# Kernel optimization log

Hardware: AMD Instinct MI355X
Metric: run time of the kernel (lower is better)

The kernel has to match this reference:

```python
"""One inference step (DEPTH layers) of a hybrid decoder with parallel gated token mixers.

Per layer (sandwich RMSNorm around every sub-layer, Conformer-style macaron FFNs):
  x = x + 0.5 * RMSNorm_post(SwiGLU_1(RMSNorm_pre(x)))
  h = RMSNorm(x); u = h @ W_in  (single combined projection, columns partitioned as
      [A_b | A_c | A_x | B_x | B_gate | gate_A | gate_B])
      branch A (short gated conv): yA = W_outA( A_b * dwconv3( A_c * A_x ) )
      branch B (Griffin recurrent block): yB = W_outB( gelu(B_gate) * RG-LRU( dwconv4(B_x) ) )
      m = (sigmoid(gate_A) * yA + sigmoid(gate_B) * yB) @ W_o
  x = x + RMSNorm_post(m)
  x = x + 0.5 * RMSNorm_post(SwiGLU_2(RMSNorm_pre(x)))
16 learned meta tokens are prepended to every prompt sequence and dropped from y_prompt.

Inputs:
  x_prompt      (BATCH, SEQ, D_MODEL)
  x_sample      (DEC_BATCH, DEC_SEQ, D_MODEL)
  state_conv_a  (DEPTH, DEC_BATCH, CONV_A_W-1, D_CONV)  last rows of A_c*A_x (conv-A input)
  state_conv_b  (DEPTH, DEC_BATCH, CONV_B_W-1, D_RNN)   last rows of B_x (conv-B input)
  state_rglru   (DEPTH, DEC_BATCH, D_RNN)               RG-LRU hidden state
  meta_tokens   (N_META, D_MODEL), then per-layer weights with leading DEPTH axis.
Output tuple:
  (y_prompt (BATCH, SEQ, D_MODEL),
   y_sample (DEC_BATCH, DEC_SEQ, D_MODEL),
   new_conv_a_prompt (DEPTH, BATCH, CONV_A_W-1, D_CONV),
   new_conv_b_prompt (DEPTH, BATCH, CONV_B_W-1, D_RNN),
   new_rglru_prompt  (DEPTH, BATCH, D_RNN),
   new_conv_a_sample (DEPTH, DEC_BATCH, CONV_A_W-1, D_CONV),
   new_conv_b_sample (DEPTH, DEC_BATCH, CONV_B_W-1, D_RNN),
   new_rglru_sample  (DEPTH, DEC_BATCH, D_RNN))
"""
import jax, jax.numpy as jnp
from jax import lax

D_MODEL = 1024
BATCH = 8
SEQ = 2048
DEPTH = 1
DEC_BATCH = 128
DEC_SEQ = 1

N_META = 16
D_CONV = D_MODEL
CONV_A_W = 3
D_RNN = D_MODEL
N_RNN_HEADS = 16
RNN_HEAD_DIM = D_RNN // N_RNN_HEADS
CONV_B_W = 4
RG_C = 8.0
D_FF = 2816
D_IN = 3 * D_CONV + 2 * D_RNN + 2 * D_MODEL
EPS = 1e-6


def _rmsnorm(x, g):
    xf = x.astype(jnp.float32)
    y = xf * lax.rsqrt(jnp.mean(xf * xf, axis=-1, keepdims=True) + EPS) * g.astype(jnp.float32)
    return y.astype(x.dtype)


def _swiglu(x, w_gate, w_up, w_down):
    return (jax.nn.silu(x @ w_gate) * (x @ w_up)) @ w_down


def _causal_dwconv(x, buf, w):
    T = x.shape[1]
    K = w.shape[0]
    xp = jnp.concatenate([buf.astype(x.dtype), x], axis=1)
    y = xp[:, 0:T] * w[0]
    for k in range(1, K):
        y = y + xp[:, k:k + T] * w[k]
    return y, xp[:, xp.shape[1] - (K - 1):]


def _rglru(x, h0, w_r, b_r, w_i, b_i, lam):
    Bsz, T, _ = x.shape
    xh = x.reshape(Bsz, T, N_RNN_HEADS, RNN_HEAD_DIM)
    r = jax.nn.sigmoid((jnp.einsum('bthi,hij->bthj', xh, w_r).reshape(Bsz, T, D_RNN) + b_r).astype(jnp.float32))
    i = jax.nn.sigmoid((jnp.einsum('bthi,hij->bthj', xh, w_i).reshape(Bsz, T, D_RNN) + b_i).astype(jnp.float32))
    log_a = -RG_C * r * jax.nn.softplus(-lam.astype(jnp.float32))
    a = jnp.exp(log_a)
    u = jnp.sqrt(-jnp.expm1(2.0 * log_a)) * (i * x.astype(jnp.float32))

    def step(h, au):
        a_t, u_t = au
        h = a_t * h + u_t
        return h, h

    h_last, hs = lax.scan(step, h0, (jnp.swapaxes(a, 0, 1), jnp.swapaxes(u, 0, 1)))
    return jnp.swapaxes(hs, 0, 1).astype(x.dtype), h_last


def _mixer(h, buf_a, buf_b, h0, p):
    u = h @ p['w_in']
    idx = [D_CONV, 2 * D_CONV, 3 * D_CONV, 3 * D_CONV + D_RNN,
           3 * D_CONV + 2 * D_RNN, 3 * D_CONV + 2 * D_RNN + D_MODEL]
    a_b, a_c, a_x, b_x, b_gate, g_a, g_b = jnp.split(u, idx, axis=-1)
    conv_a, new_buf_a = _causal_dwconv(a_c * a_x, buf_a, p['conv_a_w'])
    y_a = (a_b * conv_a) @ p['w_out_a']
    conv_b, new_buf_b = _causal_dwconv(b_x, buf_b, p['conv_b_w'])
    conv_b = conv_b + p['conv_b_b']
    rg, h_last = _rglru(conv_b, h0, p['w_rg_r'], p['b_rg_r'], p['w_rg_i'], p['b_rg_i'], p['rg_lambda'])
    y_b = (jax.nn.gelu(b_gate, approximate=True) * rg) @ p['w_out_b']
    merged = jax.nn.sigmoid(g_a) * y_a + jax.nn.sigmoid(g_b) * y_b
    return merged @ p['w_o'], new_buf_a, new_buf_b, h_last


def _layer(x, buf_a, buf_b, h0, p):
    x = x + 0.5 * _rmsnorm(_swiglu(_rmsnorm(x, p['g_ffn1_pre']), p['w_ffn1_gate'], p['w_ffn1_up'], p['w_ffn1_down']), p['g_ffn1_post'])
    m, nba, nbb, hl = _mixer(_rmsnorm(x, p['g_mix_pre']), buf_a, buf_b, h0, p)
    x = x + _rmsnorm(m, p['g_mix_post'])
    x = x + 0.5 * _rmsnorm(_swiglu(_rmsnorm(x, p['g_ffn2_pre']), p['w_ffn2_gate'], p['w_ffn2_up'], p['w_ffn2_down']), p['g_ffn2_post'])
    return x, nba, nbb, hl


def setup_inputs(seed: int = 0) -> dict:
    key = jax.random.key(seed)
    ks = iter(jax.random.split(key, 40))
    f32 = jnp.float32

    def nrm(shape, scale):
        return jax.random.normal(next(ks), shape, f32) * scale

    def gain(shape):
        return 1.0 + 0.05 * jax.random.normal(next(ks), shape, f32)

    L = DEPTH
    ac = jax.random.uniform(next(ks), (L, D_RNN), f32, 0.9, 0.999)
    a0 = ac ** (1.0 / RG_C)
    lam = jnp.log(a0) - jnp.log1p(-a0)
    return {
        'x_prompt': nrm((BATCH, SEQ, D_MODEL), 1.0),
        'x_sample': nrm((DEC_BATCH, DEC_SEQ, D_MODEL), 1.0),
        'state_conv_a': nrm((L, DEC_BATCH, CONV_A_W - 1, D_CONV), 1.0),
        'state_conv_b': nrm((L, DEC_BATCH, CONV_B_W - 1, D_RNN), 1.0),
        'state_rglru': nrm((L, DEC_BATCH, D_RNN), 0.5),
        'meta_tokens': nrm((N_META, D_MODEL), 1.0),
        'g_ffn1_pre': gain((L, D_MODEL)),
        'g_ffn1_post': gain((L, D_MODEL)),
        'w_ffn1_gate': nrm((L, D_MODEL, D_FF), D_MODEL ** -0.5),
        'w_ffn1_up': nrm((L, D_MODEL, D_FF), D_MODEL ** -0.5),
        'w_ffn1_down': nrm((L, D_FF, D_MODEL), D_FF ** -0.5),
        'g_mix_pre': gain((L, D_MODEL)),
        'g_mix_post': gain((L, D_MODEL)),
        'w_in': nrm((L, D_MODEL, D_IN), D_MODEL ** -0.5),
        'conv_a_w': nrm((L, CONV_A_W, D_CONV), CONV_A_W ** -0.5),
        'w_out_a': nrm((L, D_CONV, D_MODEL), D_CONV ** -0.5),
        'conv_b_w': nrm((L, CONV_B_W, D_RNN), CONV_B_W ** -0.5),
        'conv_b_b': nrm((L, D_RNN), 0.02),
        'w_rg_r': nrm((L, N_RNN_HEADS, RNN_HEAD_DIM, RNN_HEAD_DIM), RNN_HEAD_DIM ** -0.5),
        'b_rg_r': nrm((L, D_RNN), 0.02),
        'w_rg_i': nrm((L, N_RNN_HEADS, RNN_HEAD_DIM, RNN_HEAD_DIM), RNN_HEAD_DIM ** -0.5),
        'b_rg_i': nrm((L, D_RNN), 0.02),
        'rg_lambda': lam,
        'w_out_b': nrm((L, D_RNN, D_MODEL), D_RNN ** -0.5),
        'w_o': nrm((L, D_MODEL, D_MODEL), D_MODEL ** -0.5),
        'g_ffn2_pre': gain((L, D_MODEL)),
        'g_ffn2_post': gain((L, D_MODEL)),
        'w_ffn2_gate': nrm((L, D_MODEL, D_FF), D_MODEL ** -0.5),
        'w_ffn2_up': nrm((L, D_MODEL, D_FF), D_MODEL ** -0.5),
        'w_ffn2_down': nrm((L, D_FF, D_MODEL), D_FF ** -0.5),
    }


def reference(x_prompt, x_sample, state_conv_a, state_conv_b, state_rglru, meta_tokens,
              g_ffn1_pre, g_ffn1_post, w_ffn1_gate, w_ffn1_up, w_ffn1_down,
              g_mix_pre, g_mix_post, w_in, conv_a_w, w_out_a, conv_b_w, conv_b_b,
              w_rg_r, b_rg_r, w_rg_i, b_rg_i, rg_lambda, w_out_b, w_o,
              g_ffn2_pre, g_ffn2_post, w_ffn2_gate, w_ffn2_up, w_ffn2_down):
    Bp = x_prompt.shape[0]
    meta = jnp.broadcast_to(meta_tokens.astype(x_prompt.dtype)[None], (Bp, N_META, D_MODEL))
    xp = jnp.concatenate([meta, x_prompt], axis=1)
    xs = x_sample
    pa, pb, ph, sa, sb, sh = [], [], [], [], [], []
    for l in range(DEPTH):
        p = {
            'g_ffn1_pre': g_ffn1_pre[l], 'g_ffn1_post': g_ffn1_post[l],
            'w_ffn1_gate': w_ffn1_gate[l], 'w_ffn1_up': w_ffn1_up[l], 'w_ffn1_down': w_ffn1_down[l],
            'g_mix_pre': g_mix_pre[l], 'g_mix_post': g_mix_post[l], 'w_in': w_in[l],
            'conv_a_w': conv_a_w[l], 'w_out_a': w_out_a[l], 'conv_b_w': conv_b_w[l], 'conv_b_b': conv_b_b[l],
            'w_rg_r': w_rg_r[l], 'b_rg_r': b_rg_r[l], 'w_rg_i': w_rg_i[l], 'b_rg_i': b_rg_i[l],
            'rg_lambda': rg_lambda[l], 'w_out_b': w_out_b[l], 'w_o': w_o[l],
            'g_ffn2_pre': g_ffn2_pre[l], 'g_ffn2_post': g_ffn2_post[l],
            'w_ffn2_gate': w_ffn2_gate[l], 'w_ffn2_up': w_ffn2_up[l], 'w_ffn2_down': w_ffn2_down[l],
        }
        za = jnp.zeros((Bp, CONV_A_W - 1, D_CONV), xp.dtype)
        zb = jnp.zeros((Bp, CONV_B_W - 1, D_RNN), xp.dtype)
        zh = jnp.zeros((Bp, D_RNN), jnp.float32)
        xp, nba, nbb, nh = _layer(xp, za, zb, zh, p)
        pa.append(nba.astype(state_conv_a.dtype))
        pb.append(nbb.astype(state_conv_b.dtype))
        ph.append(nh.astype(state_rglru.dtype))
        xs, nba, nbb, nh = _layer(xs, state_conv_a[l], state_conv_b[l], state_rglru[l].astype(jnp.float32), p)
        sa.append(nba.astype(state_conv_a.dtype))
        sb.append(nbb.astype(state_conv_b.dtype))
        sh.append(nh.astype(state_rglru.dtype))
    y_prompt = xp[:, N_META:]
    y_sample = xs
    return (y_prompt, y_sample, jnp.stack(pa), jnp.stack(pb), jnp.stack(ph), jnp.stack(sa), jnp.stack(sb), jnp.stack(sh))
```

## Files before the change

### kernel.hip

```cpp
#include <hip/hip_runtime.h>
#include <hip/hip_cooperative_groups.h>
#include <cstdio>
namespace cg = cooperative_groups;

#ifndef REP_MASK
#define REP_MASK 0
#endif
#ifndef SINGLE_LAUNCH
#define SINGLE_LAUNCH 1
#endif

#define LAS __attribute__((address_space(3)))
typedef unsigned short bf16_t;
typedef short bf16x8 __attribute__((ext_vector_type(8)));
typedef float f32x4 __attribute__((ext_vector_type(4)));
typedef unsigned u32x4 __attribute__((ext_vector_type(4)));
typedef unsigned u32x2 __attribute__((ext_vector_type(2)));

constexpr int D = 1024, DFF = 2816, DIN = 7168;
constexpr int NB = 8, SEQ = 2048, NMETA = 16, TP = SEQ + NMETA;
constexpr int MP = NB * TP;
constexpr int NS = 128;
constexpr int M = MP + NS;
constexpr int CHUNK = 48, NCH = TP / CHUNK;
// ... 177 lines not shown
    bf16_t* O; size_t zO; float* P; int nz;
    __device__ __forceinline__ void operator()(const f32x4 (&acc)[2][2][4][2], const Unit& u, int wr, int wc, int fr, int fq) const {
        const int col0 = u.pn * BM + wc * 32 + 8 * fq;
        if (u.part < 0) {
            const int row0 = u.pm * BM + wr * 64 + fr; bf16_t* base = O + (size_t)u.z * zO;
#pragma unroll
            for (int ai = 0; ai < 2; ++ai)
#pragma unroll
                for (int m = 0; m < 4; ++m) { bf16_t* rowp = base + (size_t)(row0 + ai * HALF + m * 16) * D + col0;
#pragma unroll
                    for (int bj = 0; bj < 2; ++bj) { const f32x4 v0 = acc[ai][bj][m][0], v1 = acc[ai][bj][m][1];
                        u32x4 w; w.x = cvt_pk_bf16(v0[0], v0[1]); w.y = cvt_pk_bf16(v0[2], v0[3]); w.z = cvt_pk_bf16(v1[0], v1[1]); w.w = cvt_pk_bf16(v1[2], v1[3]);
                        *(u32x4*)(rowp + bj * HALF) = w; } }
        } else {
            const int row0 = wr * 64 + fr; float* base = P + (size_t)(u.part * nz + u.z) * (BM * D);
#pragma unroll
            for (int ai = 0; ai < 2; ++ai)
#pragma unroll
                for (int m = 0; m < 4; ++m) { float* rowp = base + (size_t)(row0 + ai * HALF + m * 16) * D + col0;
#pragma unroll
                    for (int bj = 0; bj < 2; ++bj) { *(f32x4*)(rowp + bj * HALF) = acc[ai][bj][m][0]; *(f32x4*)(rowp + bj * HALF + 4) = acc[ai][bj][m][1]; } }
        }
    }
};
struct EpiGU {
    static constexpr bool PERM = true;
    bf16_t* O; bool dry;
    __device__ __forceinline__ void operator()(const f32x4 (&acc)[2][2][4][2], const Unit& u, int wr, int wc, int fr, int fq) const {
        if (dry) return;
        const int row0 = u.pm * BM + wr * 64 + fr, col0 = u.pn * HALF + wc * 32 + 8 * fq;
#pragma unroll
        for (int ai = 0; ai < 2; ++ai)
#pragma unroll
            for (int m = 0; m < 4; ++m) { bf16_t* rowp = O + (size_t)(row0 + ai * HALF + m * 16) * DFF + col0;
                float v[8];
#pragma unroll
                for (int n = 0; n < 2; ++n)
#pragma unroll
                    for (int j = 0; j < 4; ++j) { const float gt = acc[ai][0][m][n][j], up = acc[ai][1][m][n][j]; v[n * 4 + j] = gt * sigm(gt) * up; }
                u32x4 w; w.x = cvt_pk_bf16(v[0], v[1]); w.y = cvt_pk_bf16(v[2], v[3]); w.z = cvt_pk_bf16(v[4], v[5]); w.w = cvt_pk_bf16(v[6], v[7]);
                *(u32x4*)rowp = w; }
    }
};
struct EpiIN {
    static constexpr bool PERM = true;
    bf16_t* U;
    __device__ __forceinline__ void operator()(const f32x4 (&acc)[2][2][4][2], const Unit& u, int wr, int wc, int fr, int fq) const {
        const int row0 = u.pm * BM + wr * 64 + fr;
        if (u.pn >= 4 && u.pn < 12) {
            const int col0 = (u.pn - 4) * HALF + wc * 32 + 8 * fq; bf16_t* base = U + 2 * SLOT;
#pragma unroll
            for (int ai = 0; ai < 2; ++ai)
#pragma unroll
                for (int m = 0; m < 4; ++m) { bf16_t* rowp = base + (size_t)(row0 + ai * HALF + m * 16) * D + col0;
                    const f32x4 v0 = acc[ai][0][m][0] * acc[ai][1][m][0], v1 = acc[ai][0][m][1] * acc[ai][1][m][1];
                    u32x4 w; w.x = cvt_pk_bf16(v0[0], v0[1]); w.y = cvt_pk_bf16(v0[2], v0[3]); w.z = cvt_pk_bf16(v1[0], v1[1]); w.w = cvt_pk_bf16(v1[2], v1[3]);
                    *(u32x4*)rowp = w; }
        } else {
            int slot, ct; if (u.pn < 4) { slot = 0; ct = u.pn; } else { const int sg = (u.pn - 12) >> 2; slot = sg == 0 ? 3 : (sg == 1 ? 1 : sg + 2); ct = (u.pn - 12) & 3; }
            const int col0 = ct * BM + wc * 32 + 8 * fq; bf16_t* base = U + (size_t)slot * SLOT;
#pragma unroll
            for (int ai = 0; ai < 2; ++ai)
#pragma unroll
                for (int m = 0; m < 4; ++m) { bf16_t* rowp = base + (size_t)(row0 + ai * HALF + m * 16) * D + col0;
#pragma unroll
                    for (int bj = 0; bj < 2; ++bj) { const f32x4 v0 = acc[ai][bj][m][0], v1 = acc[ai][bj][m][1];
                        u32x4 w; w.x = cvt_pk_bf16(v0[0], v0[1]); w.y = cvt_pk_bf16(v0[2], v0[3]); w.z = cvt_pk_bf16(v1[0], v1[1]); w.w = cvt_pk_bf16(v1[2], v1[3]);
                        *(u32x4*)(rowp + bj * HALF) = w; } }
        }
    }
};
}

__device__ __forceinline__ int conv_map(int mode, int n) {
    if (mode == 0) return n;
    if (mode == 1) return 256 * (n >> 7) + (n & 127);
    if (mode == 2) return 256 * (n >> 7) + 128 + (n & 127);
    const int seg = n >> 10, j = n & 1023;
    if (seg == 0) return j;
    if (seg == 1) return 1024 + 256 * (j >> 7) + (j & 127);
    if (seg == 2) return 1024 + 256 * (j >> 7) + 128 + (j & 127);
    return 3072 + (seg - 3) * 1024 + j;
}
__device__ __forceinline__ void conv_tile(const float* __restrict__ src, int K, int N, bf16_t* __restrict__ dst, int mode, int tile, LAS float* sl, int tid, const float* __restrict__ gk) {
    const int ntn = N >> 6; const int tk = tile / ntn, tn = tile - tk * ntn; const int k0 = tk * 64, n0 = tn * 64;
#pragma unroll
    for (int q = 0; q < 2; ++q) { const int kr = (tid >> 4) + 32 * q; const f32x4 v = *(const f32x4*)(src + (size_t)(k0 + kr) * N + n0 + (tid & 15) * 4);
        LAS float* d = sl + kr * 65 + (tid & 15) * 4; d[0] = v[0]; d[1] = v[1]; d[2] = v[2]; d[3] = v[3]; }
    __syncthreads();
    const int n = tid >> 3, ko = (tid & 7) * 8;
    float f[8];
#pragma unroll
    for (int i = 0; i < 8; ++i) f[i] = sl[(ko + i) * 65 + n];
    if (gk) {
        const f32x4 g0 = *(const f32x4*)(gk + k0 + ko), g1 = *(const f32x4*)(gk + k0 + ko + 4);
#pragma unroll
        for (int i = 0; i < 4; ++i) { f[i] *= g0[i]; f[4 + i] *= g1[i]; }
    }
    u32x4 w; w.x = cvt_pk_bf16(f[0], f[1]); w.y = cvt_pk_bf16(f[2], f[3]); w.z = cvt_pk_bf16(f[4], f[5]); w.w = cvt_pk_bf16(f[6], f[7]);
    *(u32x4*)(dst + (size_t)conv_map(mode, n0 + n) * K + k0 + ko) = w;
    __syncthreads();
}
template <int II, int K, int N, int MODE, int GI>
__device__ __forceinline__ void conv_mat(const Params& p, size_t dst, LAS unsigned char* lds, int tid) {
    constexpr int ntiles = (K >> 6) * (N >> 6);
    for (int t = blockIdx.x; t < ntiles; t += gridDim.x) conv_tile(p.in[II], K, N, (bf16_t*)(p.ws + dst), MODE, t, (LAS float*)lds, tid, GI >= 0 ? p.in[GI >= 0 ? GI : 0] : nullptr);
}
__device__ __forceinline__ void convert_set0(const Params& p, LAS unsigned char* lds, int tid) {
    conv_mat<8, 1024, 2816, 1, 6>(p, WS_WGU, lds, tid);
    conv_mat<9, 1024, 2816, 2, 6>(p, WS_WGU, lds, tid);
    conv_mat<10, 2816, 1024, 0, -1>(p, WS_WD, lds, tid);
    conv_mat<13, 1024, 7168, 3, 11>(p, WS_WIN, lds, tid);
    conv_mat<15, 1024, 1024, 0, -1>(p, WS_WOAB, lds, tid);
    conv_mat<23, 1024, 1024, 0, -1>(p, WS_WOAB + (size_t)1024 * 1024 * 2, lds, tid);
    conv_mat<24, 1024, 1024, 0, -1>(p, WS_WO, lds, tid);
}
__device__ __forceinline__ void convert_set1(const Params& p, LAS unsigned char* lds, int tid) {
    conv_mat<27, 1024, 2816, 1, 25>(p, WS_WGU, lds, tid);
    conv_mat<28, 1024, 2816, 2, 25>(p, WS_WGU, lds, tid);
    conv_mat<29, 2816, 1024, 0, -1>(p, WS_WD, lds, tid);
}

__device__ __forceinline__ void norm_phase(const Params& p, int mode, int tid, bool dry, int nsplit) {
    const int lane = tid & 63, gw = blockIdx.x * 8 + (tid >> 6), nw = gridDim.x * 8;
    const float* gpost = mode == 1 ? p.in[7] : (mode == 2 ? p.in[12] : p.in[26]);
    const float cc = mode == 2 ? 1.0f : 0.5f;
    const bf16_t* Yb = (const bf16_t*)(p.ws + WS_Y); const float* PY = (const float*)(p.ws + WS_PY); bf16_t* H = (bf16_t*)(p.ws + WS_H); float* SC = (float*)(p.ws + WS_SC);
    for (int r = gw; r < M; r += nw) {
        f32x4 xv[4];
        if (mode == 0) {
            const float* xin = x0row(p, r);
#pragma unroll
            for (int q = 0; q < 4; ++q) xv[q] = *(const f32x4*)(xin + lane * 4 + 256 * q);
        } else {
            const float sc = SC[r];
#pragma unroll
            for (int q = 0; q < 4; ++q) { const u32x2 w = *(const u32x2*)(H + (size_t)r * D + lane * 4 + 256 * q); xv[q] = (f32x4){bflo(w.x), bfhi(w.x), bflo(w.y), bfhi(w.y)} * sc; }
            f32x4 yv[4]; float ss = 0.f;
            if (r < MAINR) {
#pragma unroll
                for (int q = 0; q < 4; ++q) { const u32x2 w = *(const u32x2*)(Yb + (size_t)r * D + lane * 4 + 256 * q); yv[q] = (f32x4){bflo(w.x), bfhi(w.x), bflo(w.y), bfhi(w.y)}; }
            } else {
#pragma unroll
                for (int q = 0; q < 4; ++q) yv[q] = (f32x4){0.f, 0.f, 0.f, 0.f};
                for (int ks = 0; ks < nsplit; ++ks) {
#pragma unroll
                    for (int q = 0; q < 4; ++q) yv[q] += *(const f32x4*)(PY + ((size_t)ks * 256 + (r - MAINR)) * D + lane * 4 + 256 * q);
                }
            }
#pragma unroll
            for (int q = 0; q < 4; ++q) ss += yv[q][0] * yv[q][0] + yv[q][1] * yv[q][1] + yv[q][2] * yv[q][2] + yv[q][3] * yv[q][3];
            ss = wave_sum(ss, lane);
            const float rs = cc * rsqrtf(ss * (1.0f / D) + EPS);
#pragma unroll
            for (int q = 0; q < 4; ++q) xv[q] += yv[q] * rs * *(const f32x4*)(gpost + lane * 4 + 256 * q);
        }
        if (mode == 3) {
            float* xo;
            if (r >= MP) xo = p.out + O_YS + (size_t)(r - MP) * D;
            else { const int b = r / TP, t = r - b * TP; if (t < NMETA) continue; xo = p.out + O_YP + ((size_t)b * SEQ + (t - NMETA)) * D; }
#pragma unroll
            for (int q = 0; q < 4; ++q) *(f32x4*)(xo + lane * 4 + 256 * q) = xv[q];
        } else {
            float ss = 0.f;
#pragma unroll
            for (int q = 0; q < 4; ++q) ss += xv[q][0] * xv[q][0] + xv[q][1] * xv[q][1] + xv[q][2] * xv[q][2] + xv[q][3] * xv[q][3];
            ss = wave_sum(ss, lane);
            const float ms = ss * (1.0f / D) + EPS; const float rs = rsqrtf(ms);
            if (!dry) {
#pragma unroll
                for (int q = 0; q < 4; ++q) { const f32x4 hv = xv[q] * rs; u32x2 w; w.x = cvt_pk_bf16(hv[0], hv[1]); w.y = cvt_pk_bf16(hv[2], hv[3]);
                    *(u32x2*)(H + (size_t)r * D + lane * 4 + 256 * q) = w; }
                if (lane == 0) SC[r] = ms * rs;
            }
        }
    }
}

constexpr int WL_BYTES = 11264;
__device__ __forceinline__ void scan_item(const Params& p, int b, int j, int h, LAS unsigned char* wl, const LAS unsigned char* wlds, int lane, bool dry) {
    bf16_t* U = (bf16_t*)(p.ws + WS_U);
    const bf16_t* bx = U + 3 * SLOT; bf16_t* bg = U + 1 * SLOT; bf16_t* pp = (bf16_t*)p.out;
    float* summ = (float*)(p.ws + WS_SUMM);
    const int c = h * 64 + lane, fr = lane & 15, fq = lane >> 4;
    const size_t row0 = (size_t)b * TP + (size_t)j * CHUNK;
    const LAS unsigned char* wq = wlds + fr * 144 + fq * 16;
    float brv[4], biv[4], lcv[4];
#pragma unroll
    for (int nt = 0; nt < 4; ++nt) { const int ch = h * 64 + nt * 16 + fr; brv[nt] = p.in[19][ch]; biv[nt] = p.in[21][ch]; lcv[nt] = -8.0f * log1pf(expf(-p.in[22][ch])); }
    const float w0 = p.in[16][c], w1 = p.in[16][D + c], w2 = p.in[16][2 * D + c], w3 = p.in[16][3 * D + c], cbias = p.in[17][c];
    float xm3 = 0.f, xm2 = 0.f, xm1 = 0.f;
    if (j > 0) { xm3 = bf2f(bx[(row0 - 3) * D + c]); xm2 = bf2f(bx[(row0 - 2) * D + c]); xm1 = bf2f(bx[(row0 - 1) * D + c]); }
    float hh = 0.f, ap = 1.f;
    LAS unsigned short* cbT = (LAS unsigned short*)wl;
    LAS float* xu = (LAS float*)(wl + 2304);
    LAS float* aS = (LAS float*)(wl + 2304 + 4352);
    bf16_t xr[16], gr[16], xn[16];
#pragma unroll
    for (int tt = 0; tt < 16; ++tt) xr[tt] = bx[(row0 + tt) * D + c];
#pragma unroll
    for (int g = 0; g < 3; ++g) {
        const size_t r0 = row0 + (size_t)g * 16;
#pragma unroll
// ... 51 lines not shown
        const bf16_t* wt = (const bf16_t*)(p.ws + WS_WRG);
#pragma unroll
        for (int q = 0; q < 2; ++q) { const int e = tid + q * 512, g = e >> 9, jrow = (e >> 3) & 63, pc = e & 7;
            *(LAS u32x4*)(wlds + g * 9216 + jrow * 144 + pc * 16) = *(const u32x4*)(wt + (size_t)g * 65536 + (size_t)(h * 64 + jrow) * 64 + pc * 8); }
    }
    __syncthreads();
    const int nbh = gridDim.x >> 4;
    for (int it = (blockIdx.x >> 4) * 8 + wid; it < NB * NCH; it += nbh * 8) scan_item(p, it / NCH, it % NCH, h, wl, wlds, lane, dry);
    __syncthreads();
}
__device__ __forceinline__ void fix_phase(const Params& p, LAS unsigned char* lds, int tid, bool dry) {
    bf16_t* zb = (bf16_t*)(p.ws + WS_U) + 1 * SLOT; const bf16_t* pp = (const bf16_t*)p.out;
    const float* summ = (const float*)(p.ws + WS_SUMM);
    LAS float* cs = (LAS float*)lds;
    for (int it = blockIdx.x; it < NB * (NCH - 1); it += gridDim.x) {
        const int b = it / (NCH - 1), j = it % (NCH - 1) + 1;
#pragma unroll
        for (int cq = 0; cq < 2; ++cq) {
            const int c = tid + cq * 512; const float* sp = summ + ((size_t)b * NCH * D + c) * 2; float hh = 0.f;
            for (int i0 = 0; i0 < j; i0 += 16) {
                float va[16], vh[16];
#pragma unroll
                for (int k = 0; k < 16; ++k) { if (i0 + k < j) { const float2 v = *(const float2*)(sp + (size_t)(i0 + k) * D * 2); va[k] = v.x; vh[k] = v.y; } else { va[k] = 1.f; vh[k] = 0.f; } }
#pragma unroll
                for (int k = 0; k < 16; ++k) hh = va[k] * hh + vh[k];
            }
            cs[c] = hh;
            if (j == NCH - 1) { const float2 v = *(const float2*)(sp + (size_t)j * D * 2); p.out[O_RGP + (size_t)b * D + c] = v.x * hh + v.y; }
        }
        __syncthreads();
        const size_t row0 = (size_t)b * TP + (size_t)j * CHUNK;
#pragma unroll 4
        for (int q = 0; q < CHUNK * 128 / 512; ++q) {
            const int e = tid + q * 512, tt = e >> 7, vc = e & 127; const size_t o = (row0 + tt) * D + vc * 8;
            const u32x4 zq = *(const u32x4*)(zb + o), pq = *(const u32x4*)(pp + o);
            const f32x4 c0 = *(const LAS f32x4*)(cs + vc * 8), c1 = *(const LAS f32x4*)(cs + vc * 8 + 4);
            u32x4 w;
            w.x = cvt_pk_bf16(bflo(zq.x) + bflo(pq.x) * c0[0], bfhi(zq.x) + bfhi(pq.x) * c0[1]); w.y = cvt_pk_bf16(bflo(zq.y) + bflo(pq.y) * c0[2], bfhi(zq.y) + bfhi(pq.y) * c0[3]);
            w.z = cvt_pk_bf16(bflo(zq.z) + bflo(pq.z) * c1[0], bfhi(zq.z) + bfhi(pq.z) * c1[1]); w.w = cvt_pk_bf16(bflo(zq.w) + bflo(pq.w) * c1[2], bfhi(zq.w) + bfhi(pq.w) * c1[3]);
            if (!dry) *(u32x4*)(zb + o) = w;
        }
        __syncthreads();
    }
}
__device__ __forceinline__ void za_phase(const Params& p, int tid, bool dry) {
    bf16_t* U = (bf16_t*)(p.ws + WS_U); bf16_t* ab = U; const bf16_t* ca = U + 2 * SLOT;
    const float* cw = p.in[14];
    for (int idx = blockIdx.x * 512 + tid; idx < NB * 129 * 128; idx += gridDim.x * 512) {
        const int vc = idx & 127, tb = (idx >> 7) % 129, b = idx / (128 * 129); const int c0 = vc * 8;
        float w[3][8];
#pragma unroll
        for (int k = 0; k < 3; ++k) { const f32x4 a = *(const f32x4*)(cw + k * D + c0), bq = *(const f32x4*)(cw + k * D + c0 + 4);
#pragma unroll
            for (int e = 0; e < 4; ++e) { w[k][e] = a[e]; w[k][4 + e] = bq[e]; } }
        const size_t r0 = (size_t)b * TP + (size_t)tb * 16;
        float p2[8], p1[8];
        if (tb > 0) { const u32x4 q2 = *(const u32x4*)(ca + (r0 - 2) * D + c0), q1 = *(const u32x4*)(ca + (r0 - 1) * D + c0);
#pragma unroll
            for (int e = 0; e < 4; ++e) { p2[2 * e] = bflo(q2[e]); p2[2 * e + 1] = bfhi(q2[e]); p1[2 * e] = bflo(q1[e]); p1[2 * e + 1] = bfhi(q1[e]); } }
        else {
#pragma unroll
            for (int e = 0; e < 8; ++e) { p2[e] = 0.f; p1[e] = 0.f; } }
#pragma unroll 4
        for (int tt = 0; tt < 16; ++tt) {
            const u32x4 qc = *(const u32x4*)(ca + (r0 + tt) * D + c0), qa = *(const u32x4*)(ab + (r0 + tt) * D + c0);
            float cv[8], av[8], zv[8];
#pragma unroll
            for (int e = 0; e < 4; ++e) { cv[2 * e] = bflo(qc[e]); cv[2 * e + 1] = bfhi(qc[e]); av[2 * e] = bflo(qa[e]); av[2 * e + 1] = bfhi(qa[e]); }
#pragma unroll
            for (int e = 0; e < 8; ++e) { zv[e] = av[e] * (w[0][e] * p2[e] + w[1][e] * p1[e] + w[2][e] * cv[e]); p2[e] = p1[e]; p1[e] = cv[e]; }
            u32x4 o; o.x = cvt_pk_bf16(zv[0], zv[1]); o.y = cvt_pk_bf16(zv[2], zv[3]); o.z = cvt_pk_bf16(zv[4], zv[5]); o.w = cvt_pk_bf16(zv[6], zv[7]);
            if (!dry) *(u32x4*)(ab + (r0 + tt) * D + c0) = o;
        }
        if (tb == 128) {
            float* o2 = p.out + O_CAP + ((size_t)b * 2 + 0) * D + c0; float* o1 = p.out + O_CAP + ((size_t)b * 2 + 1) * D + c0;
            *(f32x4*)o2 = (f32x4){p2[0], p2[1], p2[2], p2[3]}; *(f32x4*)(o2 + 4) = (f32x4){p2[4], p2[5], p2[6], p2[7]};
            *(f32x4*)o1 = (f32x4){p1[0], p1[1], p1[2], p1[3]}; *(f32x4*)(o1 + 4) = (f32x4){p1[4], p1[5], p1[6], p1[7]};
        }
    }
}
__device__ __forceinline__ void sample_phase(const Params& p, LAS unsigned char* lds, int tid) {
    bf16_t* U = (bf16_t*)(p.ws + WS_U);
    LAS float* cbs = (LAS float*)lds;
    for (int it = gridDim.x - 1 - blockIdx.x; it < NS / 4; it += gridDim.x) {
#pragma unroll 2
        for (int e = tid; e < 4 * D; e += 512) {
            const int s = it * 4 + (e >> 10), c = e & 1023; const size_t ro = (size_t)(MP + s) * D + c;
            const float cav = bf2f(U[2 * SLOT + ro]), abv = bf2f(U[ro]);
            const float s0 = p.in[2][((size_t)s * 2 + 0) * D + c], s1 = p.in[2][((size_t)s * 2 + 1) * D + c];
            const float cva = p.in[14][c] * s0 + p.in[14][D + c] * s1 + p.in[14][2 * D + c] * cav;
            U[ro] = f2bf(abv * cva);
            p.out[O_CAS + ((size_t)s * 2 + 0) * D + c] = s1; p.out[O_CAS + ((size_t)s * 2 + 1) * D + c] = cav;
            const float bxv = bf2f(U[3 * SLOT + ro]);
            const float t0 = p.in[3][((size_t)s * 3 + 0) * D + c], t1 = p.in[3][((size_t)s * 3 + 1) * D + c], t2 = p.in[3][((size_t)s * 3 + 2) * D + c];
            const float cb = p.in[16][c] * t0 + p.in[16][D + c] * t1 + p.in[16][2 * D + c] * t2 + p.in[16][3 * D + c] * bxv + p.in[17][c];
            p.out[O_CBS + ((size_t)s * 3 + 0) * D + c] = t1; p.out[O_CBS + ((size_t)s * 3 + 1) * D + c] = t2; p.out[O_CBS + ((size_t)s * 3 + 2) * D + c] = bxv;
            cbs[e] = cb;
        }
        __syncthreads();
#pragma unroll 1
        for (int cq = 0; cq < 2; ++cq) {
            const int c = tid + cq * 512, h = c >> 6, jj = c & 63;
            float ar[4] = {0.f, 0.f, 0.f, 0.f}, ai[4] = {0.f, 0.f, 0.f, 0.f};
            const float* wr_ = p.in[18] + (size_t)h * 4096 + jj; const float* wi_ = p.in[20] + (size_t)h * 4096 + jj;
#pragma unroll 16
            for (int i = 0; i < 64; ++i) { const float wrv = wr_[i * 64], wiv = wi_[i * 64];
#pragma unroll
                for (int s = 0; s < 4; ++s) { const float x = cbs[s * D + h * 64 + i]; ar[s] += x * wrv; ai[s] += x * wiv; } }
            const float lc = -8.0f * log1pf(expf(-p.in[22][c])), brc = p.in[19][c], bic = p.in[21][c];
#pragma unroll
            for (int s = 0; s < 4; ++s) { const int sg = it * 4 + s; const size_t ro = (size_t)(MP + sg) * D + c;
                const float r = sigm(ar[s] + brc), ig = sigm(ai[s] + bic); const float la = lc * r; const float a = expf(la); const float mult = sqrtf(-expm1f(2.0f * la));
                const float hn = a * p.in[4][(size_t)sg * D + c] + mult * ig * cbs[s * D + c];
                p.out[O_RGS + (size_t)sg * D + c] = hn;
                U[1 * SLOT + ro] = f2bf(gelu_tanh(bf2f(U[1 * SLOT + ro])) * hn); }
        }
        __syncthreads();
    }
}

__device__ __forceinline__ void merge_phase(const Params& p, int tid) {
    const bf16_t* U = (const bf16_t*)(p.ws + WS_U); bf16_t* H = (bf16_t*)p.out; const float* PO = (const float*)(p.ws + WS_POAB);
    for (size_t i = (size_t)blockIdx.x * 512 + tid; i < SLOT / 8; i += (size_t)gridDim.x * 512) {
        const u32x4 ga = *(const u32x4*)(U + 4 * SLOT + i * 8), gb = *(const u32x4*)(U + 5 * SLOT + i * 8);
        float ya[8], yb[8];
        const int row = (int)(i >> 7);
        if (row < MAINR) {
            const u32x4 a = *(const u32x4*)(U + 2 * SLOT + i * 8), b = *(const u32x4*)(U + 3 * SLOT + i * 8);
#pragma unroll
            for (int e = 0; e < 4; ++e) { ya[2 * e] = bflo(a[e]); ya[2 * e + 1] = bfhi(a[e]); yb[2 * e] = bflo(b[e]); yb[2 * e + 1] = bfhi(b[e]); }
        } else {
            const size_t o = (size_t)(row - MAINR) * D + (size_t)(i & 127) * 8;
#pragma unroll
            for (int e = 0; e < 8; ++e) { ya[e] = 0.f; yb[e] = 0.f; }
#pragma unroll
            for (int ks = 0; ks < 4; ++ks) {
                const f32x4 a0 = *(const f32x4*)(PO + (size_t)(ks * 2 + 0) * (256 * D) + o), a1 = *(const f32x4*)(PO + (size_t)(ks * 2 + 0) * (256 * D) + o + 4);
                const f32x4 b0 = *(const f32x4*)(PO + (size_t)(ks * 2 + 1) * (256 * D) + o), b1 = *(const f32x4*)(PO + (size_t)(ks * 2 + 1) * (256 * D) + o + 4);
#pragma unroll
                for (int e = 0; e < 4; ++e) { ya[e] += a0[e]; ya[4 + e] += a1[e]; yb[e] += b0[e]; yb[4 + e] += b1[e]; }
            }
        }
        u32x4 o4;
#pragma unroll
        for (int e = 0; e < 4; ++e) { const float lo = sigm(bflo(ga[e])) * ya[2 * e] + sigm(bflo(gb[e])) * yb[2 * e], hi = sigm(bfhi(ga[e])) * ya[2 * e + 1] + sigm(bfhi(gb[e])) * yb[2 * e + 1]; o4[e] = cvt_pk_bf16(lo, hi); }
        *(u32x4*)(H + i * 8) = o4;
    }
}

#define XB_TMO      128
#define XB_XCNT(j)  (256  + 64 * (j))
#define XB_XSUB(j)  (1280 + 64 * (j))
#define XB_XGEN(j)  (2304 + 64 * (j))
#define XB_TOP      3328
#define XB_TOPGEN   3392
#define XCD_BAR_WORDS 3456
#define XB_SPIN_CAP (1u << 18)
__device__ __forceinline__ unsigned xb_ld(unsigned* p)              { return __hip_atomic_load(p, __ATOMIC_RELAXED, __HIP_MEMORY_SCOPE_AGENT); }
__device__ __forceinline__ unsigned xb_add(unsigned* p, unsigned v) { return __hip_atomic_fetch_add(p, v, __ATOMIC_RELAXED, __HIP_MEMORY_SCOPE_AGENT); }
__device__ __forceinline__ unsigned xb_xcc_id() { return (unsigned)__builtin_amdgcn_s_getreg((3 << 11) | 20) & 0xFu; }
#define XB_SPIN(cond, bar) do { unsigned _sp = 0; while (cond) { __builtin_amdgcn_s_sleep(1); \
    if ((++_sp & 255u) == 0u) { if (xb_ld(&(bar)[XB_TMO])) break; if (_sp > XB_SPIN_CAP) { atomicAdd(&(bar)[XB_TMO], 1u); break; } } } } while (0)
struct XcdBarrier { unsigned* bar; unsigned x; volatile LAS unsigned* st; };
__device__ __forceinline__ XcdBarrier xcd_barrier_post(unsigned* bar, volatile LAS unsigned* st) {
    XcdBarrier b; b.bar = bar; b.x = xb_xcc_id(); b.st = st;
    if (threadIdx.x == 0) (void)xb_add(&bar[XB_XCNT(b.x)], 1u);
    return b;
}
__device__ __forceinline__ void xcd_barrier_complete(unsigned* bar, unsigned x, unsigned& nloc, unsigned& nx) {
    const unsigned G = gridDim.x * gridDim.y * gridDim.z;
    unsigned sum, cnt, mine, sp = 0u;
    for (;;) {
        sum = 0u; cnt = 0u; mine = 0u;
#pragma unroll
        for (unsigned j = 0; j < 16; ++j) { const unsigned c = xb_ld(&bar[XB_XCNT(j)]); sum += c; cnt += (c > 0u) ? 1u : 0u; mine = (j == x) ? c : mine; }
        if (sum == G) break;
        __builtin_amdgcn_s_sleep(1);
        if ((++sp & 255u) == 0u) { if (xb_ld(&bar[XB_TMO])) break; if (sp > XB_SPIN_CAP) { atomicAdd(&bar[XB_TMO], 1u); break; } }
    }
    nloc = mine > 0u ? mine : 1u; nx = cnt > 0u ? cnt : 1u;
}
__device__ __forceinline__ void xcd_barrier(const XcdBarrier& b) {
    asm volatile("s_waitcnt vmcnt(0)" ::: "memory");
    __syncthreads();
    if (threadIdx.x == 0) {
        unsigned* bar = b.bar;
        __builtin_amdgcn_s_waitcnt(0);
        unsigned nloc = b.st[0], nx = b.st[1];
        if (nloc == 0u) { xcd_barrier_complete(bar, b.x, nloc, nx); b.st[0] = nloc; b.st[1] = nx; }
        const unsigned old = xb_add(&bar[XB_XSUB(b.x)], 1u);
        const unsigned gen = old / nloc;
        if (old + 1u == (gen + 1u) * nloc) {
            __builtin_amdgcn_fence(__ATOMIC_RELEASE, "agent");
            asm volatile("s_waitcnt vmcnt(0)" ::: "memory");
            const unsigned og = xb_add(&bar[XB_TOP], 1u);
            const unsigned tg = og / nx;
            if (og + 1u == (tg + 1u) * nx) xb_add(&bar[XB_TOPGEN], 1u);
            else XB_SPIN(xb_ld(&bar[XB_TOPGEN]) == tg, bar);
            __builtin_amdgcn_fence(__ATOMIC_ACQUIRE, "agent");
            xb_add(&bar[XB_XGEN(b.x)], 1u);
            asm volatile("s_waitcnt vmcnt(0)" ::: "memory");
        } else {
            XB_SPIN(xb_ld(&bar[XB_XGEN(b.x)]) == gen, bar);
            __builtin_amdgcn_fence(__ATOMIC_ACQUIRE, "agent");
            asm volatile("s_waitcnt vmcnt(0)" ::: "memory");
        }
    }
    __syncthreads();
}

constexpr int NPHASE = 14;
constexpr int LDS_BYTES = 131072 + 16;
__global__ void __launch_bounds__(512, 2) mk_fwd(Params p, int ph_lo, int ph_hi) {
    extern __shared__ __attribute__((aligned(16))) unsigned char shm[];
    LAS unsigned char* lds = (LAS unsigned char*)shm;
    cg::grid_group grid = cg::this_grid();
    if (threadIdx.x == 0) { *(LAS u32x4*)(lds + 131072) = (u32x4){0u, 0u, 0u, 0u}; }
    __syncthreads();
    const XcdBarrier xb = xcd_barrier_post((unsigned*)(p.ws + WS_BAR), (volatile LAS unsigned*)(lds + 131072));
    for (int ph2 = ph_lo * 2; ph2 < ph_hi * 2; ++ph2) {
        const int ph = ph2 >> 1; const bool dry = !(ph2 & 1);
        if (dry && !((REP_MASK >> ph) & 1)) continue;
        int tid = threadIdx.x; asm volatile("" : "+v"(tid));
        if (ph == 0) {
            convert_set0(p, lds, tid);
            bf16_t* wt = (bf16_t*)(p.ws + WS_WRG);
            for (int o = blockIdx.x * 512 + tid; o < 2 * 65536; o += gridDim.x * 512) { const int g = o >> 16, h = (o >> 12) & 15, j = (o >> 6) & 63, i = o & 63;
                wt[o] = f2bf((g ? p.in[20] : p.in[18])[(size_t)(h * 64 + i) * 64 + j]); }
            norm_phase(p, 0, tid, dry, 0);
        } else if (ph == 1 || ph == 11) {
            pg8::Gemm g{(const bf16_t*)(p.ws + WS_H), (const bf16_t*)(p.ws + WS_WGU), M, 2 * DFF, D, 0, 0};
            pg8::StaticOrder S; S.init(M, 2 * DFF, D, gridDim.x, blockIdx.x);
            pg8::EpiGU E{(bf16_t*)(p.ws + WS_ACT), dry};
            pg8::gemm_phase(lds, g, S, E);
        } else if (ph == 2 || ph == 12 || ph == 9 || ph == 7) {
            const bool dn = (ph == 2 || ph == 12), oab = (ph == 7);
            pg8::Gemm g{dn ? (const bf16_t*)(p.ws + WS_ACT) : (oab ? (const bf16_t*)(p.ws + WS_U) : (const bf16_t*)p.out), (const bf16_t*)(p.ws + (dn ? WS_WD : (oab ? WS_WOAB : WS_WO))), M, D, dn ? DFF : D, SB, (size_t)1024 * 1024 * 2};
            pg8::SplitOrder S; S.init(oab ? 2 * D : D, dn ? DFF : D, gridDim.x, blockIdx.x, dn ? 11 : 4, 4);
            pg8::EpiBF E{(bf16_t*)(p.ws + (oab ? WS_U + 2 * SB : WS_Y)), SLOT, (float*)(p.ws + (oab ? WS_POAB : WS_PY)), oab ? 2 : 1};
            pg8::gemm_phase(lds, g, S, E);
        } else if (ph == 3) {
            norm_phase(p, 1, tid, dry, 11);
        } else if (ph == 4) {
            pg8::Gemm g{(const bf16_t*)(p.ws + WS_H), (const bf16_t*)(p.ws + WS_WIN), M, DIN, D, 0, 0};
            pg8::StaticOrder S; S.init(M, DIN, D, gridDim.x, blockIdx.x);
            pg8::EpiIN E{(bf16_t*)(p.ws + WS_U)};
            pg8::gemm_phase(lds, g, S, E);
        } else if (ph == 5) {
            scan_phase(p, lds, tid, dry);
        } else if (ph == 6) {
            if (!dry) sample_phase(p, lds, tid);
            fix_phase(p, lds, tid, dry);
            za_phase(p, tid, dry);
        } else if (ph == 8) {
            merge_phase(p, tid);
        } else if (ph == 10) {
            convert_set1(p, lds, tid);
            norm_phase(p, 2, tid, dry, 4);
        } else if (ph == 13) {
            norm_phase(p, 3, tid, dry, 11);
        }
        if (ph2 + 1 < ph_hi * 2) { if (ph_hi > NPHASE) grid.sync(); else xcd_barrier(xb); }
    }
}

extern "C" void kernel_launch(void* const* d_in, const int* in_sizes, int n_in, void* d_out, int out_size, void* d_ws, size_t ws_size, hipStream_t stream) {
    if (n_in != 30 || ws_size < WS_END) { fprintf(stderr, "kernel_launch: unexpected n_in %d / ws_size %zu (need %zu)\n", n_in, ws_size, (size_t)WS_END); return; }
    Params p{};
    for (int i = 0; i < 30; ++i) p.in[i] = (const float*)d_in[i];
    p.out = (float*)d_out; p.ws = (unsigned char*)d_ws;
    (void)hipFuncSetAttribute((const void*)mk_fwd, hipFuncAttributeMaxDynamicSharedMemorySize, LDS_BYTES);
    static int grid_blocks = 0;
    if (!grid_blocks) {
        int dev = 0, cus = 0, per_cu = 0;
        (void)hipGetDevice(&dev);
        (void)hipDeviceGetAttribute(&cus, hipDeviceAttributeMultiprocessorCount, dev);
        (void)hipOccupancyMaxActiveBlocksPerMultiprocessor(&per_cu, (const void*)mk_fwd, 512, LDS_BYTES);
        if (per_cu < 1) { fprintf(stderr, "kernel_launch: occupancy query says %d blocks/CU\n", per_cu); per_cu = 1; }
        grid_blocks = cus;
    }
    (void)hipMemsetAsync((unsigned char*)d_ws + WS_BAR, 0, 16384, stream);
#if SINGLE_LAUNCH
    int lo = 0, hi = NPHASE;
    void* args[] = {&p, &lo, &hi};
    hipError_t e = hipLaunchCooperativeKernel((const void*)mk_fwd, dim3(grid_blocks), dim3(512), args, LDS_BYTES, stream);
    if (e != hipSuccess) fprintf(stderr, "cooperative launch failed: %s (grid %d)\n", hipGetErrorString(e), grid_blocks);
#else
    for (int ph = 0; ph < NPHASE; ++ph) hipLaunchKernelGGL(mk_fwd, dim3(grid_blocks), dim3(512), LDS_BYTES, stream, p, ph, ph + 1);
#endif
}
```

Baseline: 1.331 ms.

## Software-pipeline weight conversion and spread it across later GEMM phases

The fp32-to-bf16 weight conversion becomes a single table-driven loop that prefetches the next tile's global loads while the current tile is transposed through LDS. Conversion of the W_in/W_out/W_o weights moves from phase 0 to after the FFN1 down GEMM (phase 2), and the FFN2 weights move from phase 10 to after phase 9. This aims to shorten the critical startup phase and hide conversion behind GEMM tails. The sample-path RG-LRU step is also re-split so each block handles one sample with two channel halves instead of four samples per block. Correctness depends on set 2 finishing before phase 4 and set 1 before phase 11, which the grid barriers provide, but the later phases carry the extra work.

```diff
diff --git a/kernel.hip b/kernel.hip
--- a/kernel.hip
+++ b/kernel.hip
@@ -283,43 +283,57 @@
     if (seg == 2) return 1024 + 256 * (j >> 7) + 128 + (j & 127);
     return 3072 + (seg - 3) * 1024 + j;
 }
-__device__ __forceinline__ void conv_tile(const float* __restrict__ src, int K, int N, bf16_t* __restrict__ dst, int mode, int tile, LAS float* sl, int tid, const float* __restrict__ gk) {
-    const int ntn = N >> 6; const int tk = tile / ntn, tn = tile - tk * ntn; const int k0 = tk * 64, n0 = tn * 64;
-#pragma unroll
-    for (int q = 0; q < 2; ++q) { const int kr = (tid >> 4) + 32 * q; const f32x4 v = *(const f32x4*)(src + (size_t)(k0 + kr) * N + n0 + (tid & 15) * 4);
-        LAS float* d = sl + kr * 65 + (tid & 15) * 4; d[0] = v[0]; d[1] = v[1]; d[2] = v[2]; d[3] = v[3]; }
+struct ConvE { const float* src; bf16_t* dst; const float* gk; int K, N, mode, t; };
+__device__ __forceinline__ bool conv_decode(const Params& p, int set, int T, ConvE& e) {
+    if (set < 2) {
+        const int a = set ? 27 : 8; const float* gk = p.in[set ? 25 : 6];
+        if (T < 704)       { e.src = p.in[a];     e.dst = (bf16_t*)(p.ws + WS_WGU); e.gk = gk;      e.K = 1024; e.N = 2816; e.mode = 1; e.t = T; }
+        else if (T < 1408) { e.src = p.in[a + 1]; e.dst = (bf16_t*)(p.ws + WS_WGU); e.gk = gk;      e.K = 1024; e.N = 2816; e.mode = 2; e.t = T - 704; }
+        else if (T < 2112) { e.src = p.in[a + 2]; e.dst = (bf16_t*)(p.ws + WS_WD);  e.gk = nullptr; e.K = 2816; e.N = 1024; e.mode = 0; e.t = T - 1408; }
+        else return false;
+    } else {
+        if (T < 1792)      { e.src = p.in[13]; e.dst = (bf16_t*)(p.ws + WS_WIN); e.gk = p.in[11]; e.K = 1024; e.N = 7168; e.mode = 3; e.t = T; }
+        else if (T < 2048) { e.src = p.in[15]; e.dst = (bf16_t*)(p.ws + WS_WOAB); e.gk = nullptr; e.K = 1024; e.N = 1024; e.mode = 0; e.t = T - 1792; }
+        else if (T < 2304) { e.src = p.in[23]; e.dst = (bf16_t*)(p.ws + WS_WOAB + (size_t)1024 * 1024 * 2); e.gk = nullptr; e.K = 1024; e.N = 1024; e.mode = 0; e.t = T - 2048; }
+        else if (T < 2560) { e.src = p.in[24]; e.dst = (bf16_t*)(p.ws + WS_WO);  e.gk = nullptr;  e.K = 1024; e.N = 1024; e.mode = 0; e.t = T - 2304; }
+        else return false;
+    }
+    return true;
+}
+__device__ __forceinline__ void conv_load(const ConvE& e, int tid, f32x4& v0, f32x4& v1) {
+    const int ntn = e.N >> 6; const int tk = e.t / ntn, tn = e.t - tk * ntn;
+    const float* s0 = e.src + (size_t)(tk * 64 + (tid >> 4)) * e.N + tn * 64 + (tid & 15) * 4;
+    v0 = *(const f32x4*)s0; v1 = *(const f32x4*)(s0 + (size_t)32 * e.N);
+}
+__device__ __forceinline__ void conv_emit(const ConvE& e, int tid, const f32x4& v0, const f32x4& v1, LAS float* sl) {
+    const int ntn = e.N >> 6; const int tk = e.t / ntn, tn = e.t - tk * ntn; const int k0 = tk * 64, n0 = tn * 64;
+    { LAS float* d = sl + (tid >> 4) * 65 + (tid & 15) * 4; d[0] = v0[0]; d[1] = v0[1]; d[2] = v0[2]; d[3] = v0[3]; d += 32 * 65; d[0] = v1[0]; d[1] = v1[1]; d[2] = v1[2]; d[3] = v1[3]; }
     __syncthreads();
     const int n = tid >> 3, ko = (tid & 7) * 8;
     float f[8];
 #pragma unroll
     for (int i = 0; i < 8; ++i) f[i] = sl[(ko + i) * 65 + n];
-    if (gk) {
-        const f32x4 g0 = *(const f32x4*)(gk + k0 + ko), g1 = *(const f32x4*)(gk + k0 + ko + 4);
+    if (e.gk) {
+        const f32x4 g0 = *(const f32x4*)(e.gk + k0 + ko), g1 = *(const f32x4*)(e.gk + k0 + ko + 4);
 #pragma unroll
         for (int i = 0; i < 4; ++i) { f[i] *= g0[i]; f[4 + i] *= g1[i]; }
     }
     u32x4 w; w.x = cvt_pk_bf16(f[0], f[1]); w.y = cvt_pk_bf16(f[2], f[3]); w.z = cvt_pk_bf16(f[4], f[5]); w.w = cvt_pk_bf16(f[6], f[7]);
-    *(u32x4*)(dst + (size_t)conv_map(mode, n0 + n) * K + k0 + ko) = w;
+    *(u32x4*)(e.dst + (size_t)conv_map(e.mode, n0 + n) * e.K + k0 + ko) = w;
     __syncthreads();
 }
-template <int II, int K, int N, int MODE, int GI>
-__device__ __forceinline__ void conv_mat(const Params& p, size_t dst, LAS unsigned char* lds, int tid) {
-    constexpr int ntiles = (K >> 6) * (N >> 6);
-    for (int t = blockIdx.x; t < ntiles; t += gridDim.x) conv_tile(p.in[II], K, N, (bf16_t*)(p.ws + dst), MODE, t, (LAS float*)lds, tid, GI >= 0 ? p.in[GI >= 0 ? GI : 0] : nullptr);
-}
-__device__ __forceinline__ void convert_set0(const Params& p, LAS unsigned char* lds, int tid) {
-    conv_mat<8, 1024, 2816, 1, 6>(p, WS_WGU, lds, tid);
-    conv_mat<9, 1024, 2816, 2, 6>(p, WS_WGU, lds, tid);
-    conv_mat<10, 2816, 1024, 0, -1>(p, WS_WD, lds, tid);
-    conv_mat<13, 1024, 7168, 3, 11>(p, WS_WIN, lds, tid);
-    conv_mat<15, 1024, 1024, 0, -1>(p, WS_WOAB, lds, tid);
-    conv_mat<23, 1024, 1024, 0, -1>(p, WS_WOAB + (size_t)1024 * 1024 * 2, lds, tid);
-    conv_mat<24, 1024, 1024, 0, -1>(p, WS_WO, lds, tid);
-}
-__device__ __forceinline__ void convert_set1(const Params& p, LAS unsigned char* lds, int tid) {
-    conv_mat<27, 1024, 2816, 1, 25>(p, WS_WGU, lds, tid);
-    conv_mat<28, 1024, 2816, 2, 25>(p, WS_WGU, lds, tid);
-    conv_mat<29, 2816, 1024, 0, -1>(p, WS_WD, lds, tid);
+__device__ __forceinline__ void convert_set(const Params& p, int set, LAS unsigned char* lds, int tid) {
+    ConvE e, en; f32x4 v0, v1, n0 = {0.f, 0.f, 0.f, 0.f}, n1 = {0.f, 0.f, 0.f, 0.f};
+    int T = blockIdx.x;
+    bool have = conv_decode(p, set, T, e);
+    if (have) conv_load(e, tid, v0, v1);
+    while (have) {
+        T += gridDim.x;
+        const bool hn = conv_decode(p, set, T, en);
+        if (hn) conv_load(en, tid, n0, n1);
+        conv_emit(e, tid, v0, v1, (LAS float*)lds);
+        e = en; v0 = n0; v1 = n1; have = hn;
+    }
 }
 
 __device__ __forceinline__ void norm_phase(const Params& p, int mode, int tid, bool dry, int nsplit) {
@@ -537,10 +551,10 @@
 __device__ __forceinline__ void sample_phase(const Params& p, LAS unsigned char* lds, int tid) {
     bf16_t* U = (bf16_t*)(p.ws + WS_U);
     LAS float* cbs = (LAS float*)lds;
-    for (int it = gridDim.x - 1 - blockIdx.x; it < NS / 4; it += gridDim.x) {
-#pragma unroll 2
-        for (int e = tid; e < 4 * D; e += 512) {
-            const int s = it * 4 + (e >> 10), c = e & 1023; const size_t ro = (size_t)(MP + s) * D + c;
+    for (int s = (int)blockIdx.x - 128; s >= 0 && s < NS; s += 128) {
+#pragma unroll
+        for (int cq = 0; cq < 2; ++cq) {
+            const int c = tid + cq * 512; const size_t ro = (size_t)(MP + s) * D + c;
             const float cav = bf2f(U[2 * SLOT + ro]), abv = bf2f(U[ro]);
             const float s0 = p.in[2][((size_t)s * 2 + 0) * D + c], s1 = p.in[2][((size_t)s * 2 + 1) * D + c];
             const float cva = p.in[14][c] * s0 + p.in[14][D + c] * s1 + p.in[14][2 * D + c] * cav;
@@ -550,25 +564,25 @@
             const float t0 = p.in[3][((size_t)s * 3 + 0) * D + c], t1 = p.in[3][((size_t)s * 3 + 1) * D + c], t2 = p.in[3][((size_t)s * 3 + 2) * D + c];
             const float cb = p.in[16][c] * t0 + p.in[16][D + c] * t1 + p.in[16][2 * D + c] * t2 + p.in[16][3 * D + c] * bxv + p.in[17][c];
             p.out[O_CBS + ((size_t)s * 3 + 0) * D + c] = t1; p.out[O_CBS + ((size_t)s * 3 + 1) * D + c] = t2; p.out[O_CBS + ((size_t)s * 3 + 2) * D + c] = bxv;
-            cbs[e] = cb;
+            cbs[c] = cb;
         }
         __syncthreads();
-#pragma unroll 1
-        for (int cq = 0; cq < 2; ++cq) {
-            const int c = tid + cq * 512, h = c >> 6, jj = c & 63;
-            float ar[4] = {0.f, 0.f, 0.f, 0.f}, ai[4] = {0.f, 0.f, 0.f, 0.f};
+        {
+            const int h = tid >> 6, jj = tid & 63;
+            float ar0 = 0.f, ai0 = 0.f, ar1 = 0.f, ai1 = 0.f;
             const float* wr_ = p.in[18] + (size_t)h * 4096 + jj; const float* wi_ = p.in[20] + (size_t)h * 4096 + jj;
 #pragma unroll 16
-            for (int i = 0; i < 64; ++i) { const float wrv = wr_[i * 64], wiv = wi_[i * 64];
-#pragma unroll
-                for (int s = 0; s < 4; ++s) { const float x = cbs[s * D + h * 64 + i]; ar[s] += x * wrv; ai[s] += x * wiv; } }
-            const float lc = -8.0f * log1pf(expf(-p.in[22][c])), brc = p.in[19][c], bic = p.in[21][c];
-#pragma unroll
-            for (int s = 0; s < 4; ++s) { const int sg = it * 4 + s; const size_t ro = (size_t)(MP + sg) * D + c;
-                const float r = sigm(ar[s] + brc), ig = sigm(ai[s] + bic); const float la = lc * r; const float a = expf(la); const float mult = sqrtf(-expm1f(2.0f * la));
-                const float hn = a * p.in[4][(size_t)sg * D + c] + mult * ig * cbs[s * D + c];
-                p.out[O_RGS + (size_t)sg * D + c] = hn;
-                U[1 * SLOT + ro] = f2bf(gelu_tanh(bf2f(U[1 * SLOT + ro])) * hn); }
+            for (int i = 0; i < 64; ++i) { const float x0 = cbs[h * 64 + i], x1 = cbs[512 + h * 64 + i];
+                ar0 += x0 * wr_[i * 64]; ai0 += x0 * wi_[i * 64]; ar1 += x1 * wr_[8 * 4096 + i * 64]; ai1 += x1 * wi_[8 * 4096 + i * 64]; }
+#pragma unroll
+            for (int cq = 0; cq < 2; ++cq) {
+                const int c = tid + cq * 512; const size_t ro = (size_t)(MP + s) * D + c;
+                const float lc = -8.0f * log1pf(expf(-p.in[22][c]));
+                const float r = sigm((cq ? ar1 : ar0) + p.in[19][c]), ig = sigm((cq ? ai1 : ai0) + p.in[21][c]); const float la = lc * r; const float a = expf(la); const float mult = sqrtf(-expm1f(2.0f * la));
+                const float hn = a * p.in[4][(size_t)s * D + c] + mult * ig * cbs[c];
+                p.out[O_RGS + (size_t)s * D + c] = hn;
+                U[1 * SLOT + ro] = f2bf(gelu_tanh(bf2f(U[1 * SLOT + ro])) * hn);
+            }
         }
         __syncthreads();
     }
@@ -678,7 +692,7 @@
         if (dry && !((REP_MASK >> ph) & 1)) continue;
         int tid = threadIdx.x; asm volatile("" : "+v"(tid));
         if (ph == 0) {
-            convert_set0(p, lds, tid);
+            convert_set(p, 0, lds, tid);
             bf16_t* wt = (bf16_t*)(p.ws + WS_WRG);
             for (int o = blockIdx.x * 512 + tid; o < 2 * 65536; o += gridDim.x * 512) { const int g = o >> 16, h = (o >> 12) & 15, j = (o >> 6) & 63, i = o & 63;
                 wt[o] = f2bf((g ? p.in[20] : p.in[18])[(size_t)(h * 64 + i) * 64 + j]); }
@@ -694,6 +708,8 @@
             pg8::SplitOrder S; S.init(oab ? 2 * D : D, dn ? DFF : D, gridDim.x, blockIdx.x, dn ? 11 : 4, 4);
             pg8::EpiBF E{(bf16_t*)(p.ws + (oab ? WS_U + 2 * SB : WS_Y)), SLOT, (float*)(p.ws + (oab ? WS_POAB : WS_PY)), oab ? 2 : 1};
             pg8::gemm_phase(lds, g, S, E);
+            if (!dry && ph == 2) convert_set(p, 2, lds, tid);
+            if (!dry && ph == 9) convert_set(p, 1, lds, tid);
         } else if (ph == 3) {
             norm_phase(p, 1, tid, dry, 11);
         } else if (ph == 4) {
@@ -710,7 +726,6 @@
         } else if (ph == 8) {
             merge_phase(p, tid);
         } else if (ph == 10) {
-            convert_set1(p, lds, tid);
             norm_phase(p, 2, tid, dry, 4);
         } else if (ph == 13) {
             norm_phase(p, 3, tid, dry, 11);
```

After: 1.317 ms. Within noise of the previous version (-1.0%).
